# Kernel tuning notes

Measured on AMD Instinct MI355X. Metric: run time of the kernel, lower is better.

## Reference

```python
"""Hybrid bidirectional encoder layer stack (parallel gated branches), applied to two request groups with shared weights.

Each layer: adaLN-modulated RMSNorm -> ONE combined input projection whose columns are partitioned into
  branch A (windowed GQA, +-128 tokens, per-head sink logit, ALiBi): q, k, v, SiLU gate path
  branch B (multi-head latent attention, DeepSeek-V3 style, decoupled rotary key): q latent, kv latent, rotary key, SiLU gate path
  merge gates: one per-channel sigmoid gate (D_MODEL wide) per branch.
Each branch output * silu(gate path) is projected to D_MODEL, the two are merged by the sigmoid gates,
then one output projection; residual add scaled by the adaLN gate. One final RMSNorm.

Inputs:  x_prompt (BATCH, SEQ, D_MODEL), x_sample (DEC_BATCH, DEC_SEQ, D_MODEL),
         c_prompt (BATCH, D_MODEL), c_sample (DEC_BATCH, D_MODEL), weights stacked over DEPTH.
Outputs: (y_prompt (BATCH, SEQ, D_MODEL), y_sample (DEC_BATCH, DEC_SEQ, D_MODEL)).
"""
import jax
import jax.numpy as jnp
from jax import lax

D_MODEL = 1024
BATCH = 4
SEQ = 4096
DEPTH = 1
DEC_BATCH = 2
DEC_SEQ = 16384

HEAD_DIM = 64
A_HEADS = D_MODEL // 128
A_KV_HEADS = 2
A_GROUP = A_HEADS // A_KV_HEADS
A_WIDTH = A_HEADS * HEAD_DIM
A_KV_WIDTH = A_KV_HEADS * HEAD_DIM
WINDOW = 128
BLOCK = 128
B_HEADS = D_MODEL // 128
Q_LORA = 3 * D_MODEL // 8
KV_LORA = D_MODEL // 4
NOPE_DIM = 64
ROPE_DIM = 32
V_DIM = 64
B_WIDTH = B_HEADS * V_DIM
ROPE_THETA = 10000.0
EPS = 1e-6

IN_WIDTHS = (A_WIDTH, A_KV_WIDTH, A_KV_WIDTH, A_WIDTH, Q_LORA, KV_LORA, ROPE_DIM, B_WIDTH, 2 * D_MODEL)
IN_SPLITS = tuple(sum(IN_WIDTHS[: i + 1]) for i in range(len(IN_WIDTHS) - 1))
D_IN = sum(IN_WIDTHS)


def rms_norm(x, gain):
    x32 = x.astype(jnp.float32)
    y = x32 * lax.rsqrt(jnp.mean(x32 * x32, axis=-1, keepdims=True) + EPS)
    return (y * gain.astype(jnp.float32)).astype(x.dtype)


def alibi_slopes(n):
    start = 2.0 ** (-8.0 / n)
    return start ** jnp.arange(1, n + 1, dtype=jnp.float32)


def rope_tables(S, dtype):
    inv = 1.0 / (ROPE_THETA ** (jnp.arange(0, ROPE_DIM, 2, dtype=jnp.float32) / ROPE_DIM))
    ang = jnp.arange(S, dtype=jnp.float32)[:, None] * inv[None, :]
    return jnp.cos(ang).astype(dtype), jnp.sin(ang).astype(dtype)


def apply_rope(x, cos, sin):
    x1, x2 = jnp.split(x, 2, axis=-1)
    return jnp.concatenate([x1 * cos - x2 * sin, x1 * sin + x2 * cos], axis=-1)


def windowed_gqa(q, k, v, sink):
    """Bidirectional banded GQA: |t - s| <= WINDOW, ALiBi penalty, per-head sink logit.
    q (B,S,A_WIDTH), k/v (B,S,A_KV_WIDTH), sink (A_HEADS,) -> (B,S,A_WIDTH)."""
    B, S, _ = q.shape
    nb = S // BLOCK
    q = q.reshape(B, nb, BLOCK, A_KV_HEADS, A_GROUP, HEAD_DIM) * (HEAD_DIM ** -0.5)
    pad = ((0, 0), (BLOCK, BLOCK), (0, 0), (0, 0))
    kp = jnp.pad(k.reshape(B, S, A_KV_HEADS, HEAD_DIM), pad).reshape(B, nb + 2, BLOCK, A_KV_HEADS, HEAD_DIM)
    vp = jnp.pad(v.reshape(B, S, A_KV_HEADS, HEAD_DIM), pad).reshape(B, nb + 2, BLOCK, A_KV_HEADS, HEAD_DIM)
    kb = jnp.concatenate([kp[:, :-2], kp[:, 1:-1], kp[:, 2:]], axis=2)
    vb = jnp.concatenate([vp[:, :-2], vp[:, 1:-1], vp[:, 2:]], axis=2)
    s = jnp.einsum("bnqhgd,bnkhd->bnhgqk", q, kb).astype(jnp.float32)
    qi = jnp.arange(BLOCK)
    kj = jnp.arange(3 * BLOCK)
    rel = kj[None, :] - BLOCK - qi[:, None]
    kpos = jnp.arange(nb)[:, None] * BLOCK - BLOCK + kj[None, :]
    valid = (jnp.abs(rel) <= WINDOW)[None] & ((kpos >= 0) & (kpos < S))[:, None, :]
    dist = jnp.abs(rel).astype(jnp.float32)
    bias = (-alibi_slopes(A_HEADS)[:, None, None] * dist[None]).reshape(A_KV_HEADS, A_GROUP, BLOCK, 3 * BLOCK)
    s = jnp.where(valid[None, :, None, None], s + bias[None, None], -1e30)
    sink_l = sink.astype(jnp.float32).reshape(A_KV_HEADS, A_GROUP)[None, None, :, :, None, None]
    m = jnp.maximum(jnp.max(s, axis=-1, keepdims=True), sink_l)
    p = jnp.exp(s - m)
    denom = jnp.sum(p, axis=-1, keepdims=True) + jnp.exp(sink_l - m)
    p = (p / denom).astype(vb.dtype)
    o = jnp.einsum("bnhgqk,bnkhd->bnqhgd", p, vb)
    return o.reshape(B, S, A_WIDTH)


def mla(cq, ckv, kr, g_q, w_uq, g_kv, w_ukv):
    """Multi-head latent attention, bidirectional, swept over 128-query blocks.
    cq (B,S,Q_LORA), ckv (B,S,KV_LORA), kr (B,S,ROPE_DIM) -> (B,S,B_WIDTH)."""
    B, S, _ = cq.shape
    nb = S // BLOCK
    q = (rms_norm(cq, g_q) @ w_uq).reshape(B, S, B_HEADS, NOPE_DIM + ROPE_DIM)
    q_nope, q_rope = q[..., :NOPE_DIM], q[..., NOPE_DIM:]
    kv = (rms_norm(ckv, g_kv) @ w_ukv).reshape(B, S, B_HEADS, NOPE_DIM + V_DIM)
    k_nope, v = kv[..., :NOPE_DIM], kv[..., NOPE_DIM:]
    cos, sin = rope_tables(S, cq.dtype)
    q_rope = apply_rope(q_rope, cos[:, None, :], sin[:, None, :])
    k_rope = apply_rope(kr, cos, sin)
    scale = (NOPE_DIM + ROPE_DIM) ** -0.5
    q = jnp.concatenate([q_nope, q_rope], axis=-1) * scale
    k = jnp.concatenate([k_nope, jnp.broadcast_to(k_rope[:, :, None, :], (B, S, B_HEADS, ROPE_DIM))], axis=-1)
    qb = q.reshape(B, nb, BLOCK, B_HEADS, NOPE_DIM + ROPE_DIM).transpose(1, 0, 2, 3, 4)

    def attend(q_blk):
        s = jnp.einsum("bqhd,bkhd->bhqk", q_blk, k).astype(jnp.float32)
        p = jax.nn.softmax(s, axis=-1).astype(v.dtype)
        return jnp.einsum("bhqk,bkhd->bqhd", p, v)

    o = lax.map(attend, qb)
    return o.transpose(1, 0, 2, 3, 4).reshape(B, S, B_WIDTH)


def encoder_layer(x, c, w_ada, b_ada, g_norm, w_in, g_q, w_uq, g_kv, w_ukv, sink, w_oa, w_ob, w_out):
    mod = jax.nn.silu(c) @ w_ada + b_ada
    shift, scale, gate_res = jnp.split(mod, 3, axis=-1)
    h = rms_norm(x, g_norm) * (1.0 + scale[:, None, :]) + shift[:, None, :]
    proj = h @ w_in
    qa, ka, va, za, cq, ckv, kr, zb, gm = jnp.split(proj, IN_SPLITS, axis=-1)
    ya = windowed_gqa(qa, ka, va, sink) * jax.nn.silu(za)
    yb = mla(cq, ckv, kr, g_q, w_uq, g_kv, w_ukv) * jax.nn.silu(zb)
    ga, gb = jnp.split(jax.nn.sigmoid(gm), 2, axis=-1)
    merged = ga * (ya @ w_oa) + gb * (yb @ w_ob)
    return x + gate_res[:, None, :] * (merged @ w_out)


def setup_inputs(seed: int = 0) -> dict:
    key = jax.random.key(seed)
    ks = jax.random.split(key, 20)
    f32 = jnp.float32
    nrm = lambda k, shape, s: jax.random.normal(k, shape, f32) * s
    return {
        "x_prompt": nrm(ks[0], (BATCH, SEQ, D_MODEL), 1.0),
        "x_sample": nrm(ks[1], (DEC_BATCH, DEC_SEQ, D_MODEL), 1.0),
        "c_prompt": nrm(ks[2], (BATCH, D_MODEL), 1.0),
        "c_sample": nrm(ks[3], (DEC_BATCH, D_MODEL), 1.0),
        "w_ada": nrm(ks[4], (DEPTH, D_MODEL, 3 * D_MODEL), 0.5 * D_MODEL ** -0.5),
        "b_ada": nrm(ks[5], (DEPTH, 3 * D_MODEL), 0.01),
        "g_norm": 1.0 + nrm(ks[6], (DEPTH, D_MODEL), 0.01),
        "w_in": nrm(ks[7], (DEPTH, D_MODEL, D_IN), D_MODEL ** -0.5),
        "g_q": 1.0 + nrm(ks[8], (DEPTH, Q_LORA), 0.01),
        "w_uq": nrm(ks[9], (DEPTH, Q_LORA, B_HEADS * (NOPE_DIM + ROPE_DIM)), Q_LORA ** -0.5),
        "g_kv": 1.0 + nrm(ks[10], (DEPTH, KV_LORA), 0.01),
        "w_ukv": nrm(ks[11], (DEPTH, KV_LORA, B_HEADS * (NOPE_DIM + V_DIM)), KV_LORA ** -0.5),
        "sink": nrm(ks[12], (DEPTH, A_HEADS), 0.5),
        "w_oa": nrm(ks[13], (DEPTH, A_WIDTH, D_MODEL), A_WIDTH ** -0.5),
        "w_ob": nrm(ks[14], (DEPTH, B_WIDTH, D_MODEL), B_WIDTH ** -0.5),
        "w_out": nrm(ks[15], (DEPTH, D_MODEL, D_MODEL), D_MODEL ** -0.5),
        "g_final": 1.0 + nrm(ks[16], (D_MODEL,), 0.01),
    }


def reference(x_prompt, x_sample, c_prompt, c_sample, w_ada, b_ada, g_norm, w_in, g_q, w_uq, g_kv, w_ukv,
              sink, w_oa, w_ob, w_out, g_final):
    def trunk(x, c):
        for l in range(DEPTH):
            x = encoder_layer(x, c, w_ada[l], b_ada[l], g_norm[l], w_in[l], g_q[l], w_uq[l], g_kv[l], w_ukv[l],
                              sink[l], w_oa[l], w_ob[l], w_out[l])
        return rms_norm(x, g_final)

    y_prompt = trunk(x_prompt, c_prompt)
    y_sample = trunk(x_sample, c_sample)
    return (y_prompt, y_sample)
```

## Files before the change

kernel.hip:

```cpp
#include <hip/hip_runtime.h>
#include <hip/hip_cooperative_groups.h>
#include <cstdio>
#include <cstdint>
namespace cg = cooperative_groups;

#ifndef MK_N_LAUNCHES
#define MK_N_LAUNCHES 1
#endif

constexpr int DM = 1024;
constexpr int NB_P = 4, S_P = 4096, NB_S = 2, S_S = 16384;
constexpr int M_P = NB_P * S_P, M_S = NB_S * S_S, M = M_P + M_S;
constexpr int D_IN = 4512, N_IN = 4608;
constexpr int NBATCH = NB_P + NB_S;
constexpr float EPS = 1e-6f;
constexpr float LOG2E = 1.4426950408889634f;
constexpr float QA_SCALE = 0.125f * LOG2E;
constexpr float QB_SCALE = 0.10206207261596575f * LOG2E;

constexpr size_t MiB = 1u << 20;
constexpr size_t WS_MOD = 0;
constexpr size_t MOD_BYTES = (size_t)NBATCH * 3 * DM * 4;
constexpr size_t WS_KMX = WS_MOD + MOD_BYTES;
constexpr size_t WS_KMR = WS_KMX + 512;
constexpr size_t WS_BAR = 80 * 1024;
constexpr size_t WS_SSQ = 128 * 1024;
constexpr size_t WS_SSKV = WS_SSQ + (size_t)M * 4;
constexpr size_t ZERO_BYTES = 512 * 1024;
static_assert(WS_SSKV + (size_t)M * 4 <= ZERO_BYTES && WS_BAR + 3456 * 4 <= WS_SSQ, "zeroed region");
constexpr size_t WS_ROPE = ZERO_BYTES;
constexpr size_t WS_WIN = WS_ROPE + 2 * MiB;
constexpr size_t WS_WUQ = WS_WIN + (size_t)N_IN * DM * 2;
constexpr size_t WS_WUKV = WS_WUQ + (size_t)768 * 384 * 2;
constexpr size_t WS_WOA = WS_WUKV + (size_t)1024 * 256 * 2;
constexpr size_t WS_WOB = WS_WOA + (size_t)1024 * 512 * 2;
constexpr size_t WS_WOUT = WS_WOB + (size_t)1024 * 512 * 2;
static_assert(WS_WOUT + (size_t)1024 * 1024 * 2 <= 20 * MiB, "small region");
constexpr size_t WS_PA = 20 * MiB;
constexpr size_t WS_PZ = WS_PA + 72 * MiB;
constexpr size_t WS_PC = WS_PZ + 96 * MiB;
constexpr size_t WS_QB = WS_PC + 72 * MiB;
constexpr size_t WS_KN = WS_QB + 72 * MiB;
constexpr size_t WS_VB = WS_KN + 48 * MiB;
constexpr size_t WS_KR = WS_VB + 48 * MiB;
constexpr size_t WS_YA = WS_KR + 3 * MiB;
constexpr size_t WS_END = WS_YA + 48 * MiB;

typedef unsigned short bf16_t;
typedef short bf16x8 __attribute__((ext_vector_type(8)));
typedef short s16x4 __attribute__((ext_vector_type(4)));
typedef float f32x4 __attribute__((ext_vector_type(4)));
typedef float f32x2 __attribute__((ext_vector_type(2)));
typedef float f32x16 __attribute__((ext_vector_type(16)));
typedef unsigned u32x4 __attribute__((ext_vector_type(4)));
typedef unsigned u32x2 __attribute__((ext_vector_type(2)));
#define LAS __attribute__((address_space(3)))

// ... 94 lines not shown
        if constexpr (ALIGN_EPI) { if (wr == 0) PG8_BAR; }
        E(acc, cur, wr, wc, fr, fq);
        if (!has_next) break;
#pragma unroll
        for (int a = 0; a < 2; ++a)
#pragma unroll
            for (int b = 0; b < 2; ++b)
#pragma unroll
                for (int m = 0; m < 4; ++m)
#pragma unroll
                    for (int n = 0; n < 2; ++n) acc[a][b][m][n] = (f32x4){0.f, 0.f, 0.f, 0.f};
        cur = nxt; cA = nA; cB = nB; ++ui;
        if constexpr (ALIGN_EPI) { if (wr == 1) PG8_BAR; }
    }
    PG8_WAIT_V(0);
    if constexpr (!ALIGN_EPI) { if (wr == 0) PG8_BAR; }
    PG8_BAR;
#undef PG8_SA
#undef PG8_SB
#undef PG8_STAGE
#undef PG8_LDA
#undef PG8_LDB
#undef PG8_MMA
#undef PG8_WAIT_V
#undef PG8_WAIT_L
#undef PG8_BAR
#undef PG8_SCHED
}

typedef const f32x4 (&AccRef)[2][2][4][2];
__device__ __forceinline__ u32x4 pack8(f32x4 v0, f32x4 v1) { u32x4 w; w.x = cvt_pk_bf16(v0[0], v0[1]); w.y = cvt_pk_bf16(v0[2], v0[3]); w.z = cvt_pk_bf16(v1[0], v1[1]); w.w = cvt_pk_bf16(v1[2], v1[3]); return w; }

struct EpiProj {
    bf16_t *PA, *PZ, *PC, *PG, *KR; float *SSQ, *SSKV; unsigned* KMR; const f32x2* rope;
    __device__ __forceinline__ void operator()(AccRef acc, const Unit& u, int wr, int wc, int fr, int fq) const {
        bf16_t* base; int ldc, colt, act;
        if (u.pn < 3) { base = PA; ldc = 768; colt = u.pn * 256; act = 0; }
        else if (u.pn < 7) { base = PZ; ldc = 1024; colt = (u.pn - 3) * 256; act = 1; }
        else if (u.pn < 10) { base = PC; ldc = 768; colt = (u.pn - 7) * 256; act = 0; }
        else { base = PG; ldc = 2048; colt = (u.pn - 10) * 256; act = 2; }
        const int row0 = u.pm * BM + wr * 64 + fr, col0 = colt + wc * 32 + 8 * fq;
        const bool ispc = (u.pn >= 7) && (u.pn < 10);
        float rmax = 0.f;
#pragma unroll
        for (int ai = 0; ai < 2; ++ai)
#pragma unroll
            for (int m = 0; m < 4; ++m) { const int row = row0 + ai * HALF + m * 16; bf16_t* rowp = base + (size_t)row * ldc + col0;
#pragma unroll
                for (int bj = 0; bj < 2; ++bj) { f32x4 v0 = acc[ai][bj][m][0], v1 = acc[ai][bj][m][1];
                    if (act != 0) {
#pragma unroll
                        for (int e = 0; e < 4; ++e) { const float s0 = sigmoidf_fast(v0[e]), s1 = sigmoidf_fast(v1[e]); v0[e] = (act == 1) ? v0[e] * s0 : s0; v1[e] = (act == 1) ? v1[e] * s1 : s1; }
                    }
                    *(u32x4*)(rowp + bj * HALF) = pack8(v0, v1);
                    if (ispc) { const int cg = colt + bj * HALF + wc * 32;
                        if (cg < 672) {
                            float ss = (v0[0] * v0[0] + v0[1] * v0[1]) + (v0[2] * v0[2] + v0[3] * v0[3]) + (v1[0] * v1[0] + v1[1] * v1[1]) + (v1[2] * v1[2] + v1[3] * v1[3]);
                            ss += __shfl_xor(ss, 16); ss += __shfl_xor(ss, 32);
                            if (cg < 640) { if (fq == 0) atomicAdd((cg < 384 ? SSQ : SSKV) + row, ss); }
                            else { rmax = fmaxf(rmax, ss);
                                const f32x4* tp = (const f32x4*)(rope + (size_t)pos_of_row(row) * 16 + 4 * fq); const f32x4 c0 = tp[0], c1 = tp[1];
                                f32x4 w0, w1;
                                w0[0] = v0[0] * c0[0] - v0[1] * c0[1]; w0[1] = v0[0] * c0[1] + v0[1] * c0[0];
                                w0[2] = v0[2] * c0[2] - v0[3] * c0[3]; w0[3] = v0[2] * c0[3] + v0[3] * c0[2];
                                w1[0] = v1[0] * c1[0] - v1[1] * c1[1]; w1[1] = v1[0] * c1[1] + v1[1] * c1[0];
                                w1[2] = v1[2] * c1[2] - v1[3] * c1[3]; w1[3] = v1[2] * c1[3] + v1[3] * c1[2];
                                *(u32x4*)(KR + (size_t)row * 32 + 8 * fq) = pack8(w0, w1); } } } }
                asm volatile("" ::: "memory"); }
        if (u.pn == 9 && wc == 0) {
            rmax = fmaxf(rmax, __shfl_xor(rmax, 1)); rmax = fmaxf(rmax, __shfl_xor(rmax, 2)); rmax = fmaxf(rmax, __shfl_xor(rmax, 4)); rmax = fmaxf(rmax, __shfl_xor(rmax, 8));
            if (fr == 0 && fq == 0) atomicMax(KMR + batch_of_row(u.pm * BM), __float_as_uint(rmax)); }
    }
};
struct EpiQ {
    bf16_t* QB; const float* ssq; const f32x2* rope;
    __device__ __forceinline__ void operator()(AccRef acc, const Unit& u, int wr, int wc, int fr, int fq) const {
        const int row0 = u.pm * BM + wr * 64 + fr; const int colb = u.pn * BM + wc * 32 + 8 * fq;
        const int dp0 = colb % 96, dp1 = (colb + HALF) % 96;
#pragma unroll
        for (int ai = 0; ai < 2; ++ai)
#pragma unroll
            for (int m = 0; m < 4; ++m) { const int row = row0 + ai * HALF + m * 16; const float r = 1.0f / sqrtf(ssq[row] * (1.f / 384.f) + EPS); const f32x2* tr = rope + (size_t)pos_of_row(row) * 16;
#pragma unroll
                for (int bj = 0; bj < 2; ++bj) { const int dp = bj ? dp1 : dp0;
                    f32x4 v0 = acc[ai][bj][m][0] * r, v1 = acc[ai][bj][m][1] * r;
                    if (dp >= 64) { const f32x4* tp = (const f32x4*)(tr + ((dp - 64) >> 1)); const f32x4 c0 = tp[0], c1 = tp[1];
                        f32x4 w0, w1;
                        w0[0] = v0[0] * c0[0] - v0[1] * c0[1]; w0[1] = v0[0] * c0[1] + v0[1] * c0[0];
                        w0[2] = v0[2] * c0[2] - v0[3] * c0[3]; w0[3] = v0[2] * c0[3] + v0[3] * c0[2];
                        w1[0] = v1[0] * c1[0] - v1[1] * c1[1]; w1[1] = v1[0] * c1[1] + v1[1] * c1[0];
                        w1[2] = v1[2] * c1[2] - v1[3] * c1[3]; w1[3] = v1[2] * c1[3] + v1[3] * c1[2];
                        v0 = w0; v1 = w1; }
                    *(u32x4*)(QB + (size_t)row * 768 + colb + bj * HALF) = pack8(v0, v1); }
                asm volatile("" ::: "memory"); }
    }
};
struct EpiKV {
    bf16_t *KN, *VB; const float* sskv; unsigned* KMX;
    __device__ __forceinline__ void operator()(AccRef acc, const Unit& u, int wr, int wc, int fr, int fq) const {
        bf16_t* base = (u.pn < 2) ? KN : VB; const int colt = (u.pn & 1) * 256;
        const int row0 = u.pm * BM + wr * 64 + fr, col0 = colt + wc * 32 + 8 * fq;
// ... 331 lines not shown
      pw2 = (u32x4){PKW(pB1, 0), PKW(pB1, 2), PKW(pB1, 4), PKW(pB1, 6)}; pw3 = (u32x4){PKW(pB1, 8), PKW(pB1, 10), PKW(pB1, 12), PKW(pB1, 14)};
      const lds_cptr vp_ = vp0 + vs_cur; VRD(0); VRD(4); VRD(1); VRD(5); VRD(2); VRD(6); VRD(3); VRD(7);
      o[0] = MFMA(PAF(0), VFR(0), o[0]); o[1] = MFMA(PAF(0), VFR(4), o[1]); o[0] = MFMA(PAF(1), VFR(1), o[0]); o[1] = MFMA(PAF(1), VFR(5), o[1]);
      o[0] = MFMA(PAF(2), VFR(2), o[0]); o[1] = MFMA(PAF(2), VFR(6), o[1]); o[0] = MFMA(PAF(3), VFR(3), o[0]); o[1] = MFMA(PAF(3), VFR(7), o[1]); }
    { auto rr = __builtin_amdgcn_permlane32_swap(__float_as_uint(l_reg), __float_as_uint(l_reg), false, false); l_reg = __uint_as_float(rr[0]) + __uint_as_float(rr[1]); }
    if (hi == 0) wsf[32 + r32] = l_reg; asm volatile("s_waitcnt lgkmcnt(0)" ::: "memory");
    bf16_t* stg = (bf16_t*)(lds + LDS_OST) + wid * 2048;
    const bf16_t* Zw = Zu + (size_t)(wid * 32) * 1024; bf16_t* Ow = Ou + (size_t)(wid * 32) * 512;
#pragma unroll
    for (int r = 0; r < 16; ++r) { const int orow = crow(r, hi); const float rl = __builtin_amdgcn_rcpf(wsf[32 + orow]);
#pragma unroll
        for (int d0 = 0; d0 < 2; ++d0) { const float z = __uint_as_float((unsigned)Zw[(size_t)orow * 1024 + d0 * 32 + r32] << 16);
            stg[orow * 64 + d0 * 32 + r32] = (bf16_t)(cvtpk(o[d0][r] * rl * z, 0.f) & 0xffffu); } }
    asm volatile("s_waitcnt lgkmcnt(0)" ::: "memory");
#pragma unroll
    for (int i = 0; i < 4; ++i) { const int row = i * 8 + (lane >> 3), ch = lane & 7; *(u32x4*)(Ow + (size_t)row * 512 + ch * 8) = *(const u32x4*)(stg + row * 64 + ch * 8); }
    asm volatile("s_waitcnt lgkmcnt(0)\n\ts_barrier" ::: "memory");
#undef DMA_K
#undef DMA_V
#undef WAITB
#undef ROT
#undef KS
#undef EX
#undef PKW
#undef PAF
#undef VFR
#undef VRD
#undef KRD
#undef GAPA3
#undef GAPA2
#undef GAPB
#undef STEP
}
#undef SBAR
#undef PIN
#undef MFMA
#undef WAIT_BAR
}

constexpr int NWAVES = 8;
constexpr int LDS_BYTES = 147456;
static_assert(pg8::STAGE_BYTES <= 131072 && att::LDS_BYTES <= 131072 && mla::LDS_BYTES <= 131072, "LDS map");


#define XB_TMO      128
#define XB_XCNT(j)  (256  + 64 * (j))
#define XB_XSUB(j)  (1280 + 64 * (j))
#define XB_XGEN(j)  (2304 + 64 * (j))
#define XB_TOP      3328
#define XB_TOPGEN   3392
#define XCD_BAR_WORDS 3456
#define XB_SPIN_CAP (1u << 18)
__device__ __forceinline__ unsigned xb_ld(unsigned* p)              { return __hip_atomic_load(p, __ATOMIC_RELAXED, __HIP_MEMORY_SCOPE_AGENT); }
__device__ __forceinline__ unsigned xb_add(unsigned* p, unsigned v) { return __hip_atomic_fetch_add(p, v, __ATOMIC_RELAXED, __HIP_MEMORY_SCOPE_AGENT); }
__device__ __forceinline__ unsigned xb_xcc_id() { return (unsigned)__builtin_amdgcn_s_getreg((3 << 11) | 20) & 0xFu; }
#define XB_SPIN(cond, bar) do { unsigned _sp = 0; while (cond) { __builtin_amdgcn_s_sleep(1); \
    if ((++_sp & 255u) == 0u) { if (xb_ld(&(bar)[XB_TMO])) break; if (_sp > XB_SPIN_CAP) { atomicAdd(&(bar)[XB_TMO], 1u); break; } } } } while (0)
struct XcdBarrier { unsigned* bar; unsigned x; volatile LAS unsigned* st; };
__device__ __forceinline__ XcdBarrier xcd_barrier_post(unsigned* bar, volatile LAS unsigned* st) {
    XcdBarrier b; b.bar = bar; b.x = xb_xcc_id(); b.st = st;
    if (threadIdx.x == 0) (void)xb_add(&bar[XB_XCNT(b.x)], 1u);
    return b;
}
__device__ __forceinline__ void xcd_barrier_complete(unsigned* bar, unsigned x, unsigned& nloc, unsigned& nx) {
    const unsigned G = gridDim.x * gridDim.y * gridDim.z;
    unsigned sum, cnt, mine, sp = 0u;
// ... 69 lines not shown
#pragma unroll 8
    for (int i = 0; i < 32; ++i) { const int kk = 2 * i + (lane >> 5); float v = 0.f;
        if (src >= 0) { v = W[(size_t)(k0 + kk) * Nsrc + src] * cs; if (kgain) v *= kgain[k0 + kk]; }
        scr[kk * 33 + (lane & 31)] = v; }
    asm volatile("s_waitcnt lgkmcnt(0)" ::: "memory");
    const int c = lane & 7;
#pragma unroll
    for (int j = 0; j < 4; ++j) { const int n = (lane >> 3) + 8 * j; const LAS float* s = scr + (8 * c) * 33 + n;
        u32x4 o; o.x = pk2(s[0 * 33], s[1 * 33]); o.y = pk2(s[2 * 33], s[3 * 33]); o.z = pk2(s[4 * 33], s[5 * 33]); o.w = pk2(s[6 * 33], s[7 * 33]);
        *(u32x4*)(WT + (size_t)(n0 + n) * K + k0 + 8 * c) = o; }
    asm volatile("s_waitcnt lgkmcnt(0)" ::: "memory");
}

__global__ void __launch_bounds__(NWAVES * 64, 2) mk_fwd(Params p) {
    extern __shared__ __attribute__((aligned(16))) unsigned char lds[];
    cg::grid_group grid = cg::this_grid();
    volatile LAS unsigned* bst = (volatile LAS unsigned*)((LAS unsigned char*)lds + LDS_BYTES - 64);
    if (threadIdx.x < 16) bst[threadIdx.x] = 0u;
    __syncthreads();
    const XcdBarrier xbar = xcd_barrier_post((unsigned*)(p.ws + WS_BAR), bst);
    const int G = gridDim.x, bx = blockIdx.x;
    const int vcu = (G % 8 == 0) ? (bx % 8) * (G / 8) + bx / 8 : bx;
    const int NGW = G * NWAVES;
    typedef const __attribute__((address_space(4))) Params* KP;
    const KP PP = (KP)__builtin_amdgcn_kernarg_segment_ptr();
#define PHASE_PTRS() KP q_ = PP; asm volatile("" : "+s"(q_)); unsigned char* ws = q_->ws; (void)ws; \
    const float *x_p = q_->in[0], *x_s = q_->in[1], *c_p = q_->in[2], *c_s = q_->in[3], *w_ada = q_->in[4], *b_ada = q_->in[5], *g_norm = q_->in[6], *w_in = q_->in[7], *g_q = q_->in[8], *w_uq = q_->in[9], \
                *g_kv = q_->in[10], *w_ukv = q_->in[11], *sink = q_->in[12], *w_oa = q_->in[13], *w_ob = q_->in[14], *w_out = q_->in[15], *g_final = q_->in[16]; float* outp = q_->out; \
    (void)x_p; (void)x_s; (void)c_p; (void)c_s; (void)w_ada; (void)b_ada; (void)g_norm; (void)w_in; (void)g_q; (void)w_uq; (void)g_kv; (void)w_ukv; (void)sink; (void)w_oa; (void)w_ob; (void)w_out; (void)g_final; (void)outp; \
    int tid = threadIdx.x; asm volatile("" : "+v"(tid)); const int lane = tid & 63, wave = __builtin_amdgcn_readfirstlane(tid >> 6), gw = vcu * NWAVES + wave; (void)lane; (void)wave; (void)gw; \
    float* mod = (float*)(ws + WS_MOD); f32x2* rope = (f32x2*)(ws + WS_ROPE); (void)mod; (void)rope; \
    bf16_t *Win_t = (bf16_t*)(ws + WS_WIN), *Wuq_t = (bf16_t*)(ws + WS_WUQ), *Wukv_t = (bf16_t*)(ws + WS_WUKV), *Woa_t = (bf16_t*)(ws + WS_WOA), *Wob_t = (bf16_t*)(ws + WS_WOB), *Wout_t = (bf16_t*)(ws + WS_WOUT); \
    (void)Win_t; (void)Wuq_t; (void)Wukv_t; (void)Woa_t; (void)Wob_t; (void)Wout_t; \
    float *SSQ = (float*)(ws + WS_SSQ), *SSKV = (float*)(ws + WS_SSKV); unsigned *KMX = (unsigned*)(ws + WS_KMX), *KMR = (unsigned*)(ws + WS_KMR); (void)SSQ; (void)SSKV; (void)KMX; (void)KMR; \
    bf16_t *HB = (bf16_t*)(ws + WS_QB), *YA = (bf16_t*)(ws + WS_YA), *YB = (bf16_t*)(ws + WS_PA); (void)HB; (void)YA; (void)YB; \
    bf16_t *PA = (bf16_t*)(ws + WS_PA), *QB = (bf16_t*)(ws + WS_QB); (void)PA; (void)QB; \
    bf16_t *PZ = (bf16_t*)(ws + WS_PZ), *TM = (bf16_t*)(ws + WS_PZ); (void)PZ; (void)TM; \
    bf16_t *PC = (bf16_t*)(ws + WS_PC), *KN = (bf16_t*)(ws + WS_KN), *VB = (bf16_t*)(ws + WS_VB), *KR = (bf16_t*)(ws + WS_KR); (void)PC; (void)KN; (void)VB; (void)KR; \
    bf16_t* PG = (bf16_t*)outp; (void)PG;
    const int lo = p.ph_lo, hi = p.ph_hi;
    if (hi < lo) grid.sync();
#ifndef PH_MASK
#define PH_MASK 0x3ff
#endif
#define IN(k) (((PH_MASK >> (k)) & 1) && lo <= (k) && (k) < hi)
#define GBAR() xcd_barrier(xbar)
#define SEAM(k) do { if (IN(k) && IN((k) + 1)) GBAR(); } while (0)
#ifndef REP_MASK
#define REP_MASK 0
#endif
#define REPS(k) (1 + ((REP_MASK >> (k)) & 1))
#define REPSYNC() do { if (rep_) GBAR(); } while (0)

    if (IN(0)) { PHASE_PTRS();
        LAS float* scr = (LAS float*)((LAS unsigned char*)lds + wave * 16384);
        constexpr int I_IN = (DM / 64) * (N_IN / 32), I_UQ = (384 / 64) * (768 / 32), I_UKV = (256 / 64) * (1024 / 32), I_OA = (512 / 64) * (1024 / 32), I_OUT = (1024 / 64) * (1024 / 32);
        constexpr int NITEMS = I_IN + I_UQ + I_UKV + 2 * I_OA + I_OUT;
        for (int it = gw; it < NITEMS; it += NGW) {
            int r = it;
            if (r < I_IN) { transpose_item(w_in, DM, D_IN, N_IN, 0, nullptr, Win_t, scr, r, lane); continue; } r -= I_IN;
            if (r < I_UQ) { transpose_item(w_uq, 384, 768, 768, 1, g_q, Wuq_t, scr, r, lane); continue; } r -= I_UQ;
            if (r < I_UKV) { transpose_item(w_ukv, 256, 1024, 1024, 2, g_kv, Wukv_t, scr, r, lane); continue; } r -= I_UKV;
            if (r < I_OA) { transpose_item(w_oa, 512, 1024, 1024, 3, nullptr, Woa_t, scr, r, lane); continue; } r -= I_OA;
            if (r < I_OA) { transpose_item(w_ob, 512, 1024, 1024, 3, nullptr, Wob_t, scr, r, lane); continue; } r -= I_OA;
            transpose_item(w_out, 1024, 1024, 1024, 3, nullptr, Wout_t, scr, r, lane);
        }
        for (int it = gw; it < 16 * 48; it += NGW) { const int ks = it / 48, cgp = it % 48, col = cgp * 64 + lane; float a[NBATCH];
// ... 18 lines not shown
    for (int rep_ = 0; rep_ < REPS(1); ++rep_) { REPSYNC();
    if (IN(1)) { PHASE_PTRS();
        constexpr int RPW = 24;
        for (int base = gw * RPW; base < M; base += NGW * RPW) {
            int cb = -1; f32x4 ga[4], sh[4];
            for (int row = base; row < base + RPW && row < M; row += 2) {
                const int b = batch_of_row(row);
                if (b != cb) { cb = b;
#pragma unroll
                    for (int j = 0; j < 4; ++j) { const int c = 4 * lane + 256 * j;
                        const f32x4 sc = *(const f32x4*)(mod + b * 3 * DM + DM + c) + *(const f32x4*)(b_ada + DM + c);
                        sh[j] = *(const f32x4*)(mod + b * 3 * DM + c) + *(const f32x4*)(b_ada + c);
                        ga[j] = *(const f32x4*)(g_norm + c) * (sc + 1.0f); } }
                const float* xr = row < M_P ? x_p + (size_t)row * DM : x_s + (size_t)(row - M_P) * DM;
                f32x4 v[2][4]; float s0 = 0.f, s1 = 0.f;
#pragma unroll
                for (int j = 0; j < 4; ++j) { v[0][j] = *(const f32x4*)(xr + 4 * lane + 256 * j); v[1][j] = *(const f32x4*)(xr + DM + 4 * lane + 256 * j); }
#pragma unroll
                for (int j = 0; j < 4; ++j) { s0 += (v[0][j].x * v[0][j].x + v[0][j].y * v[0][j].y) + (v[0][j].z * v[0][j].z + v[0][j].w * v[0][j].w);
                                              s1 += (v[1][j].x * v[1][j].x + v[1][j].y * v[1][j].y) + (v[1][j].z * v[1][j].z + v[1][j].w * v[1][j].w); }
                const float r0 = 1.0f / sqrtf(wave_sum(s0) * (1.f / DM) + EPS), r1 = 1.0f / sqrtf(wave_sum(s1) * (1.f / DM) + EPS);
#pragma unroll
                for (int j = 0; j < 4; ++j) { const f32x4 h0 = v[0][j] * r0 * ga[j] + sh[j], h1 = v[1][j] * r1 * ga[j] + sh[j]; u32x2 w0, w1;
                    w0.x = cvt_pk_bf16(h0.x, h0.y); w0.y = cvt_pk_bf16(h0.z, h0.w); w1.x = cvt_pk_bf16(h1.x, h1.y); w1.y = cvt_pk_bf16(h1.z, h1.w);
                    *(u32x2*)(HB + (size_t)row * DM + 4 * lane + 256 * j) = w0; *(u32x2*)(HB + (size_t)(row + 1) * DM + 4 * lane + 256 * j) = w1; }
            }
        }
    }
    }
    SEAM(1);
    for (int rep_ = 0; rep_ < REPS(2); ++rep_) { REPSYNC();
    if (IN(2)) { PHASE_PTRS();
        pg8::Gemm g{HB, Win_t, M, N_IN, DM, DM}; pg8::StaticOrder S; S.init(M, N_IN, G, bx);
        pg8::EpiProj E{PA, PZ, PC, PG, KR, SSQ, SSKV, KMR, rope};
        pg8::gemm_phase<pg8::EpiProj, 1024, 1024>((LAS unsigned char*)lds, g, S, E);
    }
    }
    SEAM(2);
    for (int rep_ = 0; rep_ < REPS(3); ++rep_) { REPSYNC();
    if (IN(3)) { PHASE_PTRS();
        for (int U = vcu; U < (M / 256) * 8; U += G) { const int rb = U >> 3, h = U & 7, kvh = h >> 2; const int row0 = rb * 256;
            const int S = row0 < M_P ? S_P : S_S; const int qpos0 = pos_of_row(row0); const int seq0 = row0 - qpos0;
            const int ks = qpos0 - 128 < 0 ? 0 : qpos0 - 128, ke = qpos0 + 384 > S ? S : qpos0 + 384;
            const float slope2 = exp2f(-(float)(h + 1)) * LOG2E, sink2 = sink[h] * LOG2E;
            att::attn_unit<64, true>(PA + (size_t)row0 * 768 + h * 64, 768, PA + (size_t)seq0 * 768 + 512 + kvh * 64, 768, nullptr, PA + (size_t)seq0 * 768 + 640 + kvh * 64, 768,
                                     PZ + (size_t)row0 * 1024 + h * 64, 1024, YA + (size_t)row0 * 512 + h * 64, 512, ks / 64, (ke - ks) / 64, qpos0, slope2, sink2, (char*)lds);
        }
#ifndef NO_Q
        { pg8::Gemm g{PC, Wuq_t, M, 768, 384, 768}; pg8::StaticOrder S; S.init(M, 768, G, bx); pg8::EpiQ E{QB, SSQ, rope};
          pg8::gemm_phase<pg8::EpiQ, 384, 768>((LAS unsigned char*)lds, g, S, E); }
#endif
#ifndef NO_KV
        { pg8::Gemm g{PC + 384, Wukv_t, M, 1024, 256, 768}; pg8::StaticOrder S; S.init(M, 1024, G, bx); pg8::EpiKV E{KN, VB, SSKV, KMX};
          pg8::gemm_phase<pg8::EpiKV, 256, 768>((LAS unsigned char*)lds, g, S, E); }
#endif
    }
    }
    SEAM(3);
    for (int rep_ = 0; rep_ < REPS(5); ++rep_) { REPSYNC();
    if (IN(5)) { PHASE_PTRS();
        for (int U = vcu; U < 1536; U += G) {
            int row0, seq0, S, h, b;
            if (U < 1024) { const int i = U >> 8, v = U & 255, xcd = v >> 5, c = v & 31; const int bh = 2 * xcd + (i >> 1), qb = (i & 1) * 32 + c; b = bh >> 3; h = bh & 7;
                S = S_S; seq0 = M_P + b * S_S; row0 = seq0 + qb * 256; b += NB_P; }
            else { const int U2 = U - 1024; const int j = U2 >> 8, v = U2 & 255, xcd = v >> 5, c = v & 31; const int bh = 4 * xcd + 2 * j + (c >> 4), qb = c & 15; b = bh >> 3; h = bh & 7;
                S = S_P; seq0 = b * S_P; row0 = seq0 + qb * 256; }
            const float kmax = sqrtf(1.02f * (__uint_as_float(__hip_atomic_load(KMX + b * 16 + 2 * h, __ATOMIC_RELAXED, __HIP_MEMORY_SCOPE_AGENT)) + __uint_as_float(__hip_atomic_load(KMX + b * 16 + 2 * h + 1, __ATOMIC_RELAXED, __HIP_MEMORY_SCOPE_AGENT))
                                             + __uint_as_float(__hip_atomic_load(KMR + b, __ATOMIC_RELAXED, __HIP_MEMORY_SCOPE_AGENT))));
            mla::mla_unit(QB + (size_t)row0 * 768 + h * 96, KN + (size_t)seq0 * 512 + h * 64, KR + (size_t)seq0 * 32, VB + (size_t)seq0 * 512 + h * 64,
                          PZ + (size_t)row0 * 1024 + 512 + h * 64, YB + (size_t)row0 * 512 + h * 64, S / 64, kmax, (char*)lds);
        }
    }
    }
    SEAM(5);
    for (int rep_ = 0; rep_ < REPS(6); ++rep_) { REPSYNC();
    if (IN(6)) { PHASE_PTRS(); pg8::Gemm g{YA, Woa_t, M, 1024, 512, 512}; pg8::StaticOrder S; S.init(M, 1024, G, bx); pg8::EpiGate<true> E{TM, PG, 0};
        pg8::gemm_phase<pg8::EpiGate<true>, 512, 512>((LAS unsigned char*)lds, g, S, E); }
    SEAM(6);
    if (IN(7)) { PHASE_PTRS(); pg8::Gemm g{YB, Wob_t, M, 1024, 512, 512}; pg8::StaticOrder S; S.init(M, 1024, G, bx); pg8::EpiGate<false> E{TM, PG, 1024};
// ... 54 lines not shown
```

Baseline: 2.736 ms.

## Use precomputed key-norm bound for windowed GQA softmax, skipping online max rescaling

The projection GEMM epilogue now records, per batch and KV-head half, the maximum squared norm of branch-A key rows via atomicMax. A new windowed attention unit uses a Cauchy-Schwarz bound (query norm times max key norm, combined with the sink logit) as a fixed softmax max. This removes online max tracking and accumulator rescaling, and folds the ALiBi bias and window mask into the MFMA accumulator initialisation. The cost is extra epilogue reductions and atomics. Because the bound can sit well above the true max, it also risks exp underflow or precision loss when the bound is loose.

```diff
diff --git a/kernel.hip b/kernel.hip
--- a/kernel.hip
+++ b/kernel.hip
@@ -23,6 +23,7 @@
 constexpr size_t MOD_BYTES = (size_t)NBATCH * 3 * DM * 4;
 constexpr size_t WS_KMX = WS_MOD + MOD_BYTES;
 constexpr size_t WS_KMR = WS_KMX + 512;
+constexpr size_t WS_KMA = WS_KMX + 1024;
 constexpr size_t WS_BAR = 80 * 1024;
 constexpr size_t WS_SSQ = 128 * 1024;
 constexpr size_t WS_SSKV = WS_SSQ + (size_t)M * 4;
@@ -183,7 +184,7 @@
 __device__ __forceinline__ u32x4 pack8(f32x4 v0, f32x4 v1) { u32x4 w; w.x = cvt_pk_bf16(v0[0], v0[1]); w.y = cvt_pk_bf16(v0[2], v0[3]); w.z = cvt_pk_bf16(v1[0], v1[1]); w.w = cvt_pk_bf16(v1[2], v1[3]); return w; }
 
 struct EpiProj {
-    bf16_t *PA, *PZ, *PC, *PG, *KR; float *SSQ, *SSKV; unsigned* KMR; const f32x2* rope;
+    bf16_t *PA, *PZ, *PC, *PG, *KR; float *SSQ, *SSKV; unsigned *KMR, *KMA; const f32x2* rope;
     __device__ __forceinline__ void operator()(AccRef acc, const Unit& u, int wr, int wc, int fr, int fq) const {
         bf16_t* base; int ldc, colt, act;
         if (u.pn < 3) { base = PA; ldc = 768; colt = u.pn * 256; act = 0; }
@@ -192,7 +193,7 @@
         else { base = PG; ldc = 2048; colt = (u.pn - 10) * 256; act = 2; }
         const int row0 = u.pm * BM + wr * 64 + fr, col0 = colt + wc * 32 + 8 * fq;
         const bool ispc = (u.pn >= 7) && (u.pn < 10);
-        float rmax = 0.f;
+        float rmax = 0.f, kamax = 0.f;
 #pragma unroll
         for (int ai = 0; ai < 2; ++ai)
 #pragma unroll
@@ -204,6 +205,9 @@
                         for (int e = 0; e < 4; ++e) { const float s0 = sigmoidf_fast(v0[e]), s1 = sigmoidf_fast(v1[e]); v0[e] = (act == 1) ? v0[e] * s0 : s0; v1[e] = (act == 1) ? v1[e] * s1 : s1; }
                     }
                     *(u32x4*)(rowp + bj * HALF) = pack8(v0, v1);
+                    if (u.pn == 2 && bj == 0) {
+                        float ss = (v0[0] * v0[0] + v0[1] * v0[1]) + (v0[2] * v0[2] + v0[3] * v0[3]) + (v1[0] * v1[0] + v1[1] * v1[1]) + (v1[2] * v1[2] + v1[3] * v1[3]);
+                        ss += __shfl_xor(ss, 16); ss += __shfl_xor(ss, 32); kamax = fmaxf(kamax, ss); }
                     if (ispc) { const int cg = colt + bj * HALF + wc * 32;
                         if (cg < 672) {
                             float ss = (v0[0] * v0[0] + v0[1] * v0[1]) + (v0[2] * v0[2] + v0[3] * v0[3]) + (v1[0] * v1[0] + v1[1] * v1[1]) + (v1[2] * v1[2] + v1[3] * v1[3]);
@@ -218,6 +222,9 @@
                                 w1[2] = v1[2] * c1[2] - v1[3] * c1[3]; w1[3] = v1[2] * c1[3] + v1[3] * c1[2];
                                 *(u32x4*)(KR + (size_t)row * 32 + 8 * fq) = pack8(w0, w1); } } } }
                 asm volatile("" ::: "memory"); }
+        if (u.pn == 2) {
+            kamax = fmaxf(kamax, __shfl_xor(kamax, 1)); kamax = fmaxf(kamax, __shfl_xor(kamax, 2)); kamax = fmaxf(kamax, __shfl_xor(kamax, 4)); kamax = fmaxf(kamax, __shfl_xor(kamax, 8));
+            if (fr == 0 && fq == 0) atomicMax(KMA + batch_of_row(u.pm * BM) * 4 + wc, __float_as_uint(kamax)); }
         if (u.pn == 9 && wc == 0) {
             rmax = fmaxf(rmax, __shfl_xor(rmax, 1)); rmax = fmaxf(rmax, __shfl_xor(rmax, 2)); rmax = fmaxf(rmax, __shfl_xor(rmax, 4)); rmax = fmaxf(rmax, __shfl_xor(rmax, 8));
             if (fr == 0 && fq == 0) atomicMax(KMR + batch_of_row(u.pm * BM), __float_as_uint(rmax)); }
@@ -615,6 +622,131 @@
 #undef GAPB
 #undef STEP
 }
+
+__device__ __forceinline__ void win_unit(const bf16_t* __restrict__ Qu, const bf16_t* __restrict__ Kh, const bf16_t* __restrict__ Vh, const bf16_t* __restrict__ Zu, bf16_t* __restrict__ Ou,
+                                         int t0, int NT, int qpos0, float slope2, float sink2, float kmax, char* lds) {
+    int tid = threadIdx.x; asm volatile("" : "+v"(tid));
+    const int lane = tid & 63, r32 = lane & 31, hi = lane >> 5; const int wid = __builtin_amdgcn_readfirstlane(tid >> 6);
+    const unsigned lds0 = (unsigned)(uintptr_t)lds; float* wsf = (float*)(lds + LDS_WS) + wid * 64;
+    const bf16_t* ksrc = Kh + (size_t)(t0 * 64 + lane) * 768 + wid * 8;
+    const bf16_t* vsrc = Vh + (size_t)(t0 * 64 + 16 * (wid & 3) + (lane >> 2)) * 768 + (wid >> 2) * 32 + (lane & 3) * 8;
+    const unsigned kdst = lds0 + LDS_K + wid * 1024, vdst = lds0 + LDS_V + wid * 1024;
+#define DMA_K(t, slot) glds16(ksrc + (size_t)(t) * 64 * 768, (unsigned)__builtin_amdgcn_readfirstlane(kdst + (slot)))
+#define DMA_V(t, slot) glds16(vsrc + (size_t)(t) * 64 * 768, (unsigned)__builtin_amdgcn_readfirstlane(vdst + (slot)))
+    const lds_cptr vp0 = (lds_cptr)lds + LDS_V + ((lane >> 4) & 1) * 32 + (lane & 3) * 8 + (4 * hi + ((lane & 15) >> 2)) * 64;
+    const lds_cptr kp0 = (lds_cptr)lds + LDS_K + hi * 1024 + r32 * 16;
+    DMA_K(0, 0); DMA_V(0, 0); DMA_K(1, KSLOT);
+    bf16x8 qr[4];
+    const bf16_t* Qw = Qu + (size_t)(wid * 32 + r32) * 768 + hi * 8;
+#pragma unroll
+    for (int d0 = 0; d0 < 4; ++d0) qr[d0] = *reinterpret_cast<const bf16x8*>(Qw + d0 * 16);
+    DMA_K(2, 2 * KSLOT);
+    float qs = 0.f;
+#pragma unroll
+    for (int d0 = 0; d0 < 4; ++d0)
+#pragma unroll
+        for (int e = 0; e < 8; ++e) { const float v = __uint_as_float((unsigned)(unsigned short)qr[d0][e] << 16); qs += v * v; }
+    { auto rr = __builtin_amdgcn_permlane32_swap(__float_as_uint(qs), __float_as_uint(qs), false, false); qs = __uint_as_float(rr[0]) + __uint_as_float(rr[1]); }
+    const float mrow = fmaxf(sink2, sqrtf(qs) * kmax * 1.001f + 1e-3f), negm = -mrow, nslope = -slope2;
+    const int qposl = qpos0 + wid * 32 + r32;
+    float l_reg = hi == 0 ? __builtin_amdgcn_exp2f(sink2 - mrow) : 0.f; f32x16 o[2]; o[0] = f32x16{}; o[1] = f32x16{};
+    f32x16 pA0, pA1, pB0, pB1; bf16x8 kf[8]; s16x4 vlo[8], vhi[8]; u32x4 pw0, pw1, pw2, pw3;
+    int vs_prev = 0, vs_cur = 0, vs_next = VSLOT;
+#define ROT() do { vs_prev = vs_cur; vs_cur = vs_next; vs_next = (vs_next == 2 * VSLOT) ? 0 : vs_next + VSLOT; } while (0)
+#define KS(t) (((t) & 3) * KSLOT)
+#define EX(v) __builtin_amdgcn_exp2f(v)
+#define BIAS(C0, C1, t) do { const float db_ = (float)((t0 + (t)) * 64 + 4 * hi - qposl); \
+    _Pragma("unroll") for (int r = 0; r < 16; ++r) { const float d0_ = db_ + (float)((r & 3) + 8 * (r >> 2)), d1_ = d0_ + 32.f; const float a0_ = __builtin_fabsf(d0_), a1_ = __builtin_fabsf(d1_); \
+        C0[r] = a0_ <= 128.f ? __builtin_fmaf(nslope, a0_, negm) : -1e30f; C1[r] = a1_ <= 128.f ? __builtin_fmaf(nslope, a1_, negm) : -1e30f; } } while (0)
+    WAIT_BAR(3);
+    BIAS(pA0, pA1, 0);
+#pragma unroll
+    for (int i = 0; i < 8; ++i) kf[i] = kld(kp0 + (i >> 1) * 2048 + (i & 1) * 512);
+#pragma unroll
+    for (int d0 = 0; d0 < 4; ++d0) { pA0 = MFMA(kf[2 * d0], qr[d0], pA0); pA1 = MFMA(kf[2 * d0 + 1], qr[d0], pA1); }
+#pragma unroll
+    for (int r = 0; r < 16; ++r) { pA0[r] = EX(pA0[r]); pA1[r] = EX(pA1[r]); }
+    WAIT_BAR(0);
+    DMA_K(3, 3 * KSLOT); DMA_V(1, VSLOT); ROT();
+    kf[0] = kld(kp0 + KS(1)); kf[1] = kld(kp0 + KS(1) + 512);
+#define PKW(P, i) cvtpk(P[i], P[i + 1])
+#define PAF(k) __builtin_bit_cast(bf16x8, pw##k)
+#define VFR(i) (bf16x8){vlo[i][0], vlo[i][1], vlo[i][2], vlo[i][3], vhi[i][0], vhi[i][1], vhi[i][2], vhi[i][3]}
+#define VRD(i) do { vlo[i] = vtr(vp_ + (((i) >> 2) * 4096 + ((i) & 3) * 1024)); vhi[i] = vtr(vp_ + (((i) >> 2) * 4096 + ((i) & 3) * 1024 + 512)); } while (0)
+#define KRD(i) do { kf[i] = kld(kp_ + ((i) >> 1) * 2048 + ((i) & 1) * 512); } while (0)
+#define GAPA(MF, a0, a1, a2, a3, W0, W1, PW) do { MF; sacc += a0; sacc += a1; sacc += a2; sacc += a3; W0; W1; PIN(PW); PIN(sacc); SBAR(); } while (0)
+#define GAPB(MF, X, i) do { MF; X[i] = EX(X[i]); X[i + 1] = EX(X[i + 1]); X[i + 2] = EX(X[i + 2]); X[i + 3] = EX(X[i + 3]); PIN(X); SBAR(); } while (0)
+#define STEP(C0, C1, P0, P1, t, GK, GV, GL) do { SBAR(); \
+    BIAS(C0, C1, t); PIN(C0); PIN(C1); SBAR(); \
+    const lds_cptr kp_ = kp0 + KS(t); const lds_cptr vp_ = vp0 + vs_prev; float sacc = P0[0] + P0[1]; \
+    KRD(2); SBAR(); GAPA(C0 = MFMA(kf[0], qr[0], C0), P0[2],  P0[3],  P0[4],  P0[5],  pw0[0] = PKW(P0, 0),  pw0[1] = PKW(P0, 2),  pw0); \
+    KRD(3); SBAR(); GAPA(C1 = MFMA(kf[1], qr[0], C1), P0[6],  P0[7],  P0[8],  P0[9],  pw0[2] = PKW(P0, 4),  pw0[3] = PKW(P0, 6),  pw0); \
+    KRD(4); SBAR(); GAPA(C0 = MFMA(kf[2], qr[1], C0), P0[10], P0[11], P0[12], P0[13], pw1[0] = PKW(P0, 8),  pw1[1] = PKW(P0, 10), pw1); \
+    KRD(5); SBAR(); GAPA(C1 = MFMA(kf[3], qr[1], C1), P0[14], P0[15], P1[0],  P1[1],  pw1[2] = PKW(P0, 12), pw1[3] = PKW(P0, 14), pw1); \
+    KRD(6); SBAR(); GAPA(C0 = MFMA(kf[4], qr[2], C0), P1[2],  P1[3],  P1[4],  P1[5],  pw2[0] = PKW(P1, 0),  pw2[1] = PKW(P1, 2),  pw2); \
+    KRD(7); SBAR(); GAPA(C1 = MFMA(kf[5], qr[2], C1), P1[6],  P1[7],  P1[8],  P1[9],  pw2[2] = PKW(P1, 4),  pw2[3] = PKW(P1, 6),  pw2); \
+    VRD(0); SBAR(); GAPA(C0 = MFMA(kf[6], qr[3], C0), P1[10], P1[11], P1[12], P1[13], pw3[0] = PKW(P1, 8),  pw3[1] = PKW(P1, 10), pw3); \
+    VRD(4); SBAR(); GAPA(C1 = MFMA(kf[7], qr[3], C1), P1[14], P1[15], 0.f,    0.f,    pw3[2] = PKW(P1, 12), pw3[3] = PKW(P1, 14), pw3); \
+    l_reg += sacc; \
+    if (GK) DMA_K((t) + 3, KS((t) + 3)); if (GV) DMA_V((t) + 1, vs_next); \
+    SBAR(); \
+    VRD(1); SBAR(); GAPB(o[0] = MFMA(PAF(0), VFR(0), o[0]), C0, 0); \
+    VRD(5); SBAR(); GAPB(o[1] = MFMA(PAF(0), VFR(4), o[1]), C0, 4); \
+    VRD(2); SBAR(); GAPB(o[0] = MFMA(PAF(1), VFR(1), o[0]), C0, 8); \
+    VRD(6); SBAR(); GAPB(o[1] = MFMA(PAF(1), VFR(5), o[1]), C0, 12); \
+    VRD(3); SBAR(); GAPB(o[0] = MFMA(PAF(2), VFR(2), o[0]), C1, 0); \
+    VRD(7); SBAR(); GAPB(o[1] = MFMA(PAF(2), VFR(6), o[1]), C1, 4); \
+    if (GL) { kf[0] = kld(kp0 + KS((t) + 1)); kf[1] = kld(kp0 + KS((t) + 1) + 512); } SBAR(); \
+                    GAPB(o[0] = MFMA(PAF(3), VFR(3), o[0]), C1, 8); \
+                    GAPB(o[1] = MFMA(PAF(3), VFR(7), o[1]), C1, 12); \
+    } while (0)
+    int t = 1;
+    for (; t + 4 < NT; t += 2) {
+        STEP(pB0, pB1, pA0, pA1, t, true, true, true);     WAIT_BAR(2); ROT();
+        STEP(pA0, pA1, pB0, pB1, t + 1, true, true, true); WAIT_BAR(2); ROT();
+    }
+    STEP(pB0, pB1, pA0, pA1, t, false, true, true);      WAIT_BAR(1); ROT();
+    STEP(pA0, pA1, pB0, pB1, t + 1, false, true, true);  WAIT_BAR(0); ROT();
+    STEP(pB0, pB1, pA0, pA1, t + 2, false, false, false);
+    { float sacc = pB0[0] + pB0[1];
+#pragma unroll
+      for (int r = 2; r < 16; ++r) sacc += pB0[r];
+#pragma unroll
+      for (int r = 0; r < 16; ++r) sacc += pB1[r];
+      l_reg += sacc;
+      pw0 = (u32x4){PKW(pB0, 0), PKW(pB0, 2), PKW(pB0, 4), PKW(pB0, 6)}; pw1 = (u32x4){PKW(pB0, 8), PKW(pB0, 10), PKW(pB0, 12), PKW(pB0, 14)};
+      pw2 = (u32x4){PKW(pB1, 0), PKW(pB1, 2), PKW(pB1, 4), PKW(pB1, 6)}; pw3 = (u32x4){PKW(pB1, 8), PKW(pB1, 10), PKW(pB1, 12), PKW(pB1, 14)};
+      const lds_cptr vp_ = vp0 + vs_cur; VRD(0); VRD(4); VRD(1); VRD(5); VRD(2); VRD(6); VRD(3); VRD(7);
+      o[0] = MFMA(PAF(0), VFR(0), o[0]); o[1] = MFMA(PAF(0), VFR(4), o[1]); o[0] = MFMA(PAF(1), VFR(1), o[0]); o[1] = MFMA(PAF(1), VFR(5), o[1]);
+      o[0] = MFMA(PAF(2), VFR(2), o[0]); o[1] = MFMA(PAF(2), VFR(6), o[1]); o[0] = MFMA(PAF(3), VFR(3), o[0]); o[1] = MFMA(PAF(3), VFR(7), o[1]); }
+    { auto rr = __builtin_amdgcn_permlane32_swap(__float_as_uint(l_reg), __float_as_uint(l_reg), false, false); l_reg = __uint_as_float(rr[0]) + __uint_as_float(rr[1]); }
+    if (hi == 0) wsf[32 + r32] = l_reg; asm volatile("s_waitcnt lgkmcnt(0)" ::: "memory");
+    bf16_t* stg = (bf16_t*)(lds + LDS_OST) + wid * 2048;
+    const bf16_t* Zw = Zu + (size_t)(wid * 32) * 1024; bf16_t* Ow = Ou + (size_t)(wid * 32) * 512;
+#pragma unroll
+    for (int r = 0; r < 16; ++r) { const int orow = crow(r, hi); const float rl = __builtin_amdgcn_rcpf(wsf[32 + orow]);
+#pragma unroll
+        for (int d0 = 0; d0 < 2; ++d0) { const float z = __uint_as_float((unsigned)Zw[(size_t)orow * 1024 + d0 * 32 + r32] << 16);
+            stg[orow * 64 + d0 * 32 + r32] = (bf16_t)(cvtpk(o[d0][r] * rl * z, 0.f) & 0xffffu); } }
+    asm volatile("s_waitcnt lgkmcnt(0)" ::: "memory");
+#pragma unroll
+    for (int i = 0; i < 4; ++i) { const int row = i * 8 + (lane >> 3), ch = lane & 7; *(u32x4*)(Ow + (size_t)row * 512 + ch * 8) = *(const u32x4*)(stg + row * 64 + ch * 8); }
+    asm volatile("s_waitcnt lgkmcnt(0)\n\ts_barrier" ::: "memory");
+#undef DMA_K
+#undef DMA_V
+#undef ROT
+#undef KS
+#undef EX
+#undef PKW
+#undef PAF
+#undef VFR
+#undef VRD
+#undef KRD
+#undef GAPA
+#undef BIAS
+#undef GAPB
+#undef STEP
+}
 #undef SBAR
 #undef PIN
 #undef MFMA
@@ -750,7 +882,7 @@
     float* mod = (float*)(ws + WS_MOD); f32x2* rope = (f32x2*)(ws + WS_ROPE); (void)mod; (void)rope; \
     bf16_t *Win_t = (bf16_t*)(ws + WS_WIN), *Wuq_t = (bf16_t*)(ws + WS_WUQ), *Wukv_t = (bf16_t*)(ws + WS_WUKV), *Woa_t = (bf16_t*)(ws + WS_WOA), *Wob_t = (bf16_t*)(ws + WS_WOB), *Wout_t = (bf16_t*)(ws + WS_WOUT); \
     (void)Win_t; (void)Wuq_t; (void)Wukv_t; (void)Woa_t; (void)Wob_t; (void)Wout_t; \
-    float *SSQ = (float*)(ws + WS_SSQ), *SSKV = (float*)(ws + WS_SSKV); unsigned *KMX = (unsigned*)(ws + WS_KMX), *KMR = (unsigned*)(ws + WS_KMR); (void)SSQ; (void)SSKV; (void)KMX; (void)KMR; \
+    float *SSQ = (float*)(ws + WS_SSQ), *SSKV = (float*)(ws + WS_SSKV); unsigned *KMX = (unsigned*)(ws + WS_KMX), *KMR = (unsigned*)(ws + WS_KMR), *KMA = (unsigned*)(ws + WS_KMA); (void)SSQ; (void)SSKV; (void)KMX; (void)KMR; (void)KMA; \
     bf16_t *HB = (bf16_t*)(ws + WS_QB), *YA = (bf16_t*)(ws + WS_YA), *YB = (bf16_t*)(ws + WS_PA); (void)HB; (void)YA; (void)YB; \
     bf16_t *PA = (bf16_t*)(ws + WS_PA), *QB = (bf16_t*)(ws + WS_QB); (void)PA; (void)QB; \
     bf16_t *PZ = (bf16_t*)(ws + WS_PZ), *TM = (bf16_t*)(ws + WS_PZ); (void)PZ; (void)TM; \
@@ -835,7 +967,7 @@
     for (int rep_ = 0; rep_ < REPS(2); ++rep_) { REPSYNC();
     if (IN(2)) { PHASE_PTRS();
         pg8::Gemm g{HB, Win_t, M, N_IN, DM, DM}; pg8::StaticOrder S; S.init(M, N_IN, G, bx);
-        pg8::EpiProj E{PA, PZ, PC, PG, KR, SSQ, SSKV, KMR, rope};
+        pg8::EpiProj E{PA, PZ, PC, PG, KR, SSQ, SSKV, KMR, KMA, rope};
         pg8::gemm_phase<pg8::EpiProj, 1024, 1024>((LAS unsigned char*)lds, g, S, E);
     }
     }
@@ -846,8 +978,10 @@
             const int S = row0 < M_P ? S_P : S_S; const int qpos0 = pos_of_row(row0); const int seq0 = row0 - qpos0;
             const int ks = qpos0 - 128 < 0 ? 0 : qpos0 - 128, ke = qpos0 + 384 > S ? S : qpos0 + 384;
             const float slope2 = exp2f(-(float)(h + 1)) * LOG2E, sink2 = sink[h] * LOG2E;
-            att::attn_unit<64, true>(PA + (size_t)row0 * 768 + h * 64, 768, PA + (size_t)seq0 * 768 + 512 + kvh * 64, 768, nullptr, PA + (size_t)seq0 * 768 + 640 + kvh * 64, 768,
-                                     PZ + (size_t)row0 * 1024 + h * 64, 1024, YA + (size_t)row0 * 512 + h * 64, 512, ks / 64, (ke - ks) / 64, qpos0, slope2, sink2, (char*)lds);
+            const int bb = batch_of_row(row0);
+            const float kmaxa = sqrtf(1.02f * (__uint_as_float(__hip_atomic_load(KMA + bb * 4 + 2 * kvh, __ATOMIC_RELAXED, __HIP_MEMORY_SCOPE_AGENT)) + __uint_as_float(__hip_atomic_load(KMA + bb * 4 + 2 * kvh + 1, __ATOMIC_RELAXED, __HIP_MEMORY_SCOPE_AGENT))));
+            mla::win_unit(PA + (size_t)row0 * 768 + h * 64, PA + (size_t)seq0 * 768 + 512 + kvh * 64, PA + (size_t)seq0 * 768 + 640 + kvh * 64,
+                          PZ + (size_t)row0 * 1024 + h * 64, YA + (size_t)row0 * 512 + h * 64, ks / 64, (ke - ks) / 64, qpos0, slope2, sink2, kmaxa, (char*)lds);
         }
 #ifndef NO_Q
         { pg8::Gemm g{PC, Wuq_t, M, 768, 384, 768}; pg8::StaticOrder S; S.init(M, 768, G, bx); pg8::EpiQ E{QB, SSQ, rope};
```

Result: no change. 2.685 ms (-1.9%).
